# Optimization experiments

Measured on AMD Instinct MI355X. Metric: run time of the kernel, lower is better.

## Reference

```python
import math
import jax, jax.numpy as jnp
from jax import lax

D_MODEL = 1024
BATCH = 4
SEQ = 8192
DEPTH = 2

GRID_W = 64
CTX_LEN = 256
HEAD_DIM = 64
N_Q_HEADS = 8
N_KV_HEADS = 4
GROUP = N_Q_HEADS // N_KV_HEADS
Q_W = N_Q_HEADS * HEAD_DIM
KV_W = N_KV_HEADS * HEAD_DIM
QKV_W = Q_W + 2 * KV_W
CONV_W = D_MODEL // 2
MIX_IN_W = QKV_W + 3 * CONV_W
MIX_OUT_W = Q_W + CONV_W
Q_BLOCK = 128
WINDOW = 128
ROPE_THETA = 10000.0
FILT_EMB = 33
FILT_WIDTH = 64
DECAY_TARGET = 1e-2
FAST_DECAY_PCT = 0.3
SLOW_DECAY_PCT = 1.5
DECAY_SHIFT = 0.05
D_FF = 2816
N_EVEN = (DEPTH + 1) // 2
N_ODD = DEPTH // 2
NEG_INF = -1e30
RMS_EPS = 1e-6


def rmsnorm(x, g):
    xf = x.astype(jnp.float32)
    xf = xf * lax.rsqrt(jnp.mean(xf * xf, axis=-1, keepdims=True) + RMS_EPS)
    return xf.astype(x.dtype) * g


def modulate(x, g, shift, scale):
    return rmsnorm(x, g) * (1 + scale) + shift


def dwconv3(x, w):
    xp = jnp.pad(x, ((0, 0), (1, 1), (0, 0)))
    return xp[:, :-2] * w[0] + xp[:, 1:-1] * w[1] + xp[:, 2:] * w[2]


def axial_angles(rows):
    row = jnp.repeat(jnp.arange(rows), GRID_W).astype(jnp.float32)
    col = jnp.tile(jnp.arange(GRID_W), rows).astype(jnp.float32)
    n_freq = HEAD_DIM // 4
    inv = ROPE_THETA ** (-jnp.arange(n_freq, dtype=jnp.float32) / n_freq)
    return row[:, None] * inv, col[:, None] * inv


def rope_half(x, ang):
    x1, x2 = jnp.split(x, 2, axis=-1)
    cos = jnp.cos(ang).astype(x.dtype)
    sin = jnp.sin(ang).astype(x.dtype)
    return jnp.concatenate([x1 * cos - x2 * sin, x1 * sin + x2 * cos], axis=-1)


def rope_2d(x, ang_row, ang_col):
    xr, xc = jnp.split(x, 2, axis=-1)
    return jnp.concatenate([rope_half(xr, ang_row), rope_half(xc, ang_col)], axis=-1)


def split_kv(z):
    b, s, _ = z.shape
    k = z[..., :KV_W].reshape(b, s, N_KV_HEADS, HEAD_DIM).transpose(0, 2, 1, 3)
    v = z[..., KV_W:].reshape(b, s, N_KV_HEADS, HEAD_DIM).transpose(0, 2, 1, 3)
    return k, v


def split_qkv(z):
    b, s, _ = z.shape
    q = z[..., :Q_W].reshape(b, s, N_KV_HEADS, GROUP, HEAD_DIM).transpose(0, 2, 3, 1, 4)
    k, v = split_kv(z[..., Q_W:QKV_W])
    return q, k, v


def merge_heads(o):
    b, h, g, s, d = o.shape
    return o.transpose(0, 3, 1, 2, 4).reshape(b, s, h * g * d)


def attend(q, k, v, sink=None):
    s = jnp.einsum('bhgqd,bhkd->bhgqk', q, k).astype(jnp.float32) * HEAD_DIM ** -0.5
    if sink is None:
        p = jax.nn.softmax(s, axis=-1)
    else:
        sk = jnp.broadcast_to(sink.astype(jnp.float32)[None, :, :, None, None], s.shape[:-1] + (1,))
        p = jax.nn.softmax(jnp.concatenate([s, sk], axis=-1), axis=-1)[..., :-1]
    return jnp.einsum('bhgqk,bhkd->bhgqd', p.astype(v.dtype), v)


def dense_block_attention(q, k, v, kc, vc):
    b, h, g, s, d = q.shape
    nb = s // Q_BLOCK
    kk = jnp.concatenate([k, kc], axis=2)
    vv = jnp.concatenate([v, vc], axis=2)
    qb = q.reshape(b, h, g, nb, Q_BLOCK, d).transpose(3, 0, 1, 2, 4, 5)
    out = lax.map(lambda qblk: attend(qblk, kk, vv), qb)
    return out.transpose(1, 2, 3, 0, 4, 5).reshape(b, h, g, s, d)


def banded_attention(q, k, v, kc, vc, sink):
    b, h, g, s, d = q.shape
    nb = s // Q_BLOCK
    qb = q.reshape(b, h, g, nb, Q_BLOCK, d)

    def band(t):
        tp = jnp.pad(t.reshape(b, h, nb, Q_BLOCK, d), ((0, 0), (0, 0), (1, 1), (0, 0), (0, 0)))
        return jnp.concatenate([tp[:, :, :-2], tp[:, :, 1:-1], tp[:, :, 2:]], axis=3)

    kb, vb = band(k), band(v)
    scale = HEAD_DIM ** -0.5
    s_loc = jnp.einsum('bhgnqd,bhnkd->bhgnqk', qb, kb).astype(jnp.float32) * scale
    s_ctx = jnp.einsum('bhgnqd,bhkd->bhgnqk', qb, kc).astype(jnp.float32) * scale
    blk = jnp.arange(nb)[:, None, None]
    qi = blk * Q_BLOCK + jnp.arange(Q_BLOCK)[None, :, None]
    kj = (blk - 1) * Q_BLOCK + jnp.arange(3 * Q_BLOCK)[None, None, :]
    ok = (jnp.abs(kj - qi) <= WINDOW) & (kj >= 0) & (kj < s)
    s_loc = jnp.where(ok, s_loc, NEG_INF)
    sk = jnp.broadcast_to(sink.astype(jnp.float32)[None, :, :, None, None, None], s_loc.shape[:-1] + (1,))
    p = jax.nn.softmax(jnp.concatenate([s_loc, s_ctx, sk], axis=-1), axis=-1).astype(v.dtype)
    n_loc = 3 * Q_BLOCK
    o = (jnp.einsum('bhgnqk,bhnkd->bhgnqd', p[..., :n_loc], vb)
         + jnp.einsum('bhgnqk,bhkd->bhgnqd', p[..., n_loc:-1], vc))
    return o.reshape(b, h, g, s, d)


def implicit_filter(n, w1, b1, w2, b2, w3, b3, w4, freq):
    t01 = jnp.linspace(0.0, 1.0, n, dtype=jnp.float32)[:, None]
    bands = (FILT_EMB - 1) // 2
    w = 2.0 * math.pi * jnp.arange(n, dtype=jnp.float32)[:, None] / n
    f = jnp.linspace(1e-4, bands - 1, bands, dtype=jnp.float32)[None, :]
    feats = jnp.concatenate([t01, jnp.cos(f * w), -jnp.sin(f * w)], axis=-1)
    hid = jnp.sin(freq * (feats @ w1 + b1))
    hid = jnp.sin(freq * (hid @ w2 + b2))
    hid = jnp.sin(freq * (hid @ w3 + b3))
    hf = (hid @ w4).astype(jnp.float32)
    deltas = jnp.abs(jnp.linspace(math.log(DECAY_TARGET) / SLOW_DECAY_PCT,
                                  math.log(DECAY_TARGET) / FAST_DECAY_PCT, CONV_W, dtype=jnp.float32))
    window = jnp.exp(-t01 * deltas) + DECAY_SHIFT
    h_fwd = hf[:, :CONV_W] * window
    h_bwd = hf[:, CONV_W:] * window
    k = jnp.concatenate([h_fwd, jnp.zeros((1, CONV_W), jnp.float32), h_bwd[:0:-1]], axis=0)
    return k / jnp.sum(jnp.abs(k), axis=0, keepdims=True)


def hyena(z, conv_w, conv_b, w1, b1, w2, b2, w3, b3, w4, freq, bias_d):
    n = z.shape[1]
    z = dwconv3(z, conv_w) + conv_b
    x0, x1, v = jnp.split(z, 3, axis=-1)
    k = implicit_filter(n, w1, b1, w2, b2, w3, b3, w4, freq)
    u = (v * x1).astype(jnp.float32)
    y = jnp.fft.irfft(jnp.fft.rfft(u, n=2 * n, axis=1) * jnp.fft.rfft(k, n=2 * n, axis=0)[None],
                      n=2 * n, axis=1)[:, :n]
    y = y + u * bias_d
    return (y * x0.astype(jnp.float32)).astype(z.dtype)


def short_conv_mixer(z, conv_w):
    bg, cg, xv = jnp.split(z, 3, axis=-1)
    return bg * dwconv3(cg * xv, conv_w)


def conv_ffn(h, w_up, conv_w, conv_b, w_down):
    a, v = jnp.split(h @ w_up, 2, axis=-1)
    a = dwconv3(a, conv_w) + conv_b
    return (jax.nn.gelu(a) * v) @ w_down


def setup_inputs(seed: int = 0) -> dict:
    key = jax.random.key(seed)
    keys = iter(jax.random.split(key, 40))

    def nrm(shape, scale):
        return jax.random.normal(next(keys), shape, jnp.float32) * scale

    def gain(shape):
        return 1.0 + nrm(shape, 0.02)

    return {
        'x': nrm((BATCH, SEQ, D_MODEL), 1.0),
        'c': nrm((BATCH, D_MODEL), 1.0),
        'ctx': nrm((BATCH, CTX_LEN, D_MODEL), 1.0),
        'c_ctx': nrm((D_MODEL,), 1.0),
        'ada_w': nrm((DEPTH, D_MODEL, 6 * D_MODEL), 0.5 * D_MODEL ** -0.5),
        'ada_b': nrm((DEPTH, 6 * D_MODEL), 0.01),
        'norm_mix': gain((DEPTH, D_MODEL)),
        'norm_ffn': gain((DEPTH, D_MODEL)),
        'mix_w_in': nrm((DEPTH, D_MODEL, MIX_IN_W), D_MODEL ** -0.5),
        'mix_w_out': nrm((DEPTH, MIX_OUT_W, D_MODEL), MIX_OUT_W ** -0.5),
        'attn_q_norm': gain((DEPTH, HEAD_DIM)),
        'attn_k_norm': gain((DEPTH, HEAD_DIM)),
        'swa_sink': nrm((N_ODD, N_Q_HEADS), 0.5),
        'hy_conv_w': nrm((N_EVEN, 3, 3 * CONV_W), 3 ** -0.5),
        'hy_conv_b': nrm((N_EVEN, 3 * CONV_W), 0.01),
        'hy_w1': nrm((N_EVEN, FILT_EMB, FILT_WIDTH), FILT_EMB ** -0.5),
        'hy_b1': nrm((N_EVEN, FILT_WIDTH), 0.1),
        'hy_w2': nrm((N_EVEN, FILT_WIDTH, FILT_WIDTH), FILT_WIDTH ** -0.5),
        'hy_b2': nrm((N_EVEN, FILT_WIDTH), 0.1),
        'hy_w3': nrm((N_EVEN, FILT_WIDTH, FILT_WIDTH), FILT_WIDTH ** -0.5),
        'hy_b3': nrm((N_EVEN, FILT_WIDTH), 0.1),
        'hy_w4': nrm((N_EVEN, FILT_WIDTH, 2 * CONV_W), FILT_WIDTH ** -0.5),
        'hy_freq': gain((N_EVEN, FILT_WIDTH)),
        'hy_bias_d': nrm((N_EVEN, CONV_W), 1.0),
        'sc_conv_w': nrm((N_ODD, 3, CONV_W), 3 ** -0.5),
        'ffn_w_up': nrm((DEPTH, D_MODEL, 2 * D_FF), D_MODEL ** -0.5),
        'ffn_conv_w': nrm((DEPTH, 3, D_FF), 3 ** -0.5),
        'ffn_conv_b': nrm((DEPTH, D_FF), 0.01),
        'ffn_w_down': nrm((DEPTH, D_FF, D_MODEL), D_FF ** -0.5),
    }


def reference(x, c, ctx, c_ctx, ada_w, ada_b, norm_mix, norm_ffn, mix_w_in, mix_w_out,
              attn_q_norm, attn_k_norm, swa_sink, hy_conv_w, hy_conv_b, hy_w1, hy_b1, hy_w2, hy_b2,
              hy_w3, hy_b3, hy_w4, hy_freq, hy_bias_d, sc_conv_w, ffn_w_up, ffn_conv_w, ffn_conv_b,
              ffn_w_down):
    rows = x.shape[1] // GRID_W
    ang_r, ang_c = axial_angles(rows)
    xc = ctx
    for i in range(DEPTH):
        last = i == DEPTH - 1
        j = i // 2
        mod = jax.nn.silu(c) @ ada_w[i] + ada_b[i]
        mod_c = jax.nn.silu(c_ctx) @ ada_w[i] + ada_b[i]
        sh1, sc1, g1, sh2, sc2, g2 = [m[:, None, :] for m in jnp.split(mod, 6, axis=-1)]
        sh1c, sc1c, g1c, sh2c, sc2c, g2c = jnp.split(mod_c, 6, axis=-1)
        w_in = mix_w_in[i]

        h = modulate(x, norm_mix[i], sh1, sc1)
        z = h @ w_in
        q, k, v = split_qkv(z)
        q = rope_2d(rmsnorm(q, attn_q_norm[i]), ang_r, ang_c)
        k = rope_2d(rmsnorm(k, attn_k_norm[i]), ang_r, ang_c)

        hc = modulate(xc, norm_mix[i], sh1c, sc1c)
        if last:
            kc, vc = split_kv(hc @ w_in[:, Q_W:QKV_W])
        else:
            zc = hc @ w_in
            qc, kc, vc = split_qkv(zc)
            qc = rmsnorm(qc, attn_q_norm[i])
        kc = rmsnorm(kc, attn_k_norm[i])

        if i % 2 == 0:
            hy_args = (hy_conv_w[j], hy_conv_b[j], hy_w1[j], hy_b1[j], hy_w2[j], hy_b2[j],
                       hy_w3[j], hy_b3[j], hy_w4[j], hy_freq[j], hy_bias_d[j])
            o_attn = dense_block_attention(q, k, v, kc, vc)
            o_conv = hyena(z[..., QKV_W:], *hy_args)
            if not last:
                oc_attn = attend(qc, kc, vc)
                oc_conv = hyena(zc[..., QKV_W:], *hy_args)
        else:
            sink = swa_sink[j].reshape(N_KV_HEADS, GROUP)
            o_attn = banded_attention(q, k, v, kc, vc, sink)
            o_conv = short_conv_mixer(z[..., QKV_W:], sc_conv_w[j])
            if not last:
                oc_attn = attend(qc, kc, vc, sink)
                oc_conv = short_conv_mixer(zc[..., QKV_W:], sc_conv_w[j])

        y = jnp.concatenate([merge_heads(o_attn), o_conv], axis=-1) @ mix_w_out[i]
        x = x + g1 * y
        x = x + g2 * conv_ffn(modulate(x, norm_ffn[i], sh2, sc2),
                              ffn_w_up[i], ffn_conv_w[i], ffn_conv_b[i], ffn_w_down[i])
        if not last:
            yc = jnp.concatenate([merge_heads(oc_attn), oc_conv], axis=-1) @ mix_w_out[i]
            xc = xc + g1c * yc
# ... rest of the reference not shown
```

## Files before the change

### kernel.hip

```cpp
#include <hip/hip_runtime.h>
#include <hip/hip_cooperative_groups.h>
#include <hip/hip_bf16.h>
#include <cstdio>
#include <cstdint>
#include <cmath>
namespace cg = cooperative_groups;
namespace pg8 {
#define PG8_LAS __attribute__((address_space(3)))
typedef unsigned short bf16_t;
typedef short bf16x8 __attribute__((ext_vector_type(8)));
typedef float f32x4 __attribute__((ext_vector_type(4)));
typedef unsigned u32x4 __attribute__((ext_vector_type(4)));
constexpr int BM = 256, BK = 64, HALF = 128, HTB = HALF * BK * 2  , STAGE_BYTES = 8 * HTB, NXCD = 8, WGM = 8;

__host__ __device__ __forceinline__ int lds_byte(int r, int c) { const int st = (r >> 4) * 2 + (c >> 5), rr = r & 15, cc = c & 31, ob = rr * 64 + cc * 2; return st * 1024 + (ob ^ (((ob >> 9) & 1) << 5)); }
__host__ __device__ __forceinline__ void stage_rc(int b, int& R, int& C) { const int st = b / 1024, sb = b % 1024, swz = sb ^ (((sb >> 9) & 1) << 5); R = (st >> 1) * 16 + swz / 64; C = (st & 1) * 32 + (swz % 64) / 2; }
__host__ __device__ __forceinline__ int perm32(int rho) { const int n = rho >> 4, i = rho & 15; return 8 * (i >> 2) + 4 * n + (i & 3); }

struct Unit { int pm, pn; };
struct Gemm { const bf16_t* A; const bf16_t* Bt; int M, N, K; };

struct StaticOrder {
    int nM, nN, nwg, G, c;
    __host__ __device__ void init(int M, int N, int G_, int c_) { nM = M / BM; nN = N / BM; nwg = nM * nN; G = G_; c = c_; }
// ... 328 lines not shown
  if(hi==0)wsf[32+r32]=l_reg;asm volatile("s_waitcnt lgkmcnt(0)":::"memory");
  float rli[16];
  #pragma unroll
  for(int r=0;r<16;++r)rli[r]=__builtin_amdgcn_rcpf(wsf[32+crow(r,hi)]);
  bf16*Ow=Orows+(long)(wid*QBLK)*OP;
  { bf16*stg=(bf16*)(shm+LDS_OST)+wid*2048;
    #pragma unroll
    for(int r=0;r<16;++r){const int orow=crow(r,hi);
      #pragma unroll
      for(int d0=0;d0<2;++d0)stg[orow*64+d0*32+r32]=__float2bfloat16(o[d0][r]*rli[r]);}
    asm volatile("s_waitcnt lgkmcnt(0)":::"memory");
    #pragma unroll
    for(int i=0;i<4;++i){const int row=i*8+(lane>>3),ch=lane&7; const u32x4 v=*(const u32x4*)(stg+row*64+ch*8); ATTN_STORE16(Ow+(long)row*OP+ch*8,v);} }
  asm volatile("s_waitcnt lgkmcnt(0)\n\ts_barrier":::"memory");
  #undef DMA_K
  #undef DMA_V
  #undef CMASK
  #undef START
  #undef RESC
  #undef ROT
}
constexpr int ATTN_LDS_BYTES=LDS_BYTES;
#undef SBAR
#undef WAIT_BAR
}

#define LAS __attribute__((address_space(3)))
typedef unsigned short bf16;
typedef unsigned v4u __attribute__((ext_vector_type(4)));
typedef float f32x4 __attribute__((ext_vector_type(4)));

constexpr int DM = 1024, NBATCH = 4, SEQ = 8192, CTXL = 256;
constexpr int ML = NBATCH * SEQ, MC = NBATCH * CTXL, MT = ML + MC;
constexpr int ZW = 2560, FF = 2816, FF2 = 5632, CW = 512, NFFT = 16384;
constexpr int NTHR = 512;
constexpr size_t MiB = 1u << 20;
constexpr size_t WS_MOD = 0;
constexpr size_t WS_TW = 256 * 1024;
constexpr size_t WS_ROPE = 320 * 1024;
constexpr size_t WS_FSUMC = 384 * 1024;
constexpr size_t WS_BAR = 448 * 1024;
constexpr size_t WS_FSUM = 1 * MiB;
constexpr size_t WS_KC = 2 * MiB;
constexpr size_t WS_UC = 3 * MiB;
constexpr size_t WS_WB = 5 * MiB;
constexpr size_t WB_IN = 0, WB_OUT = 5 * MiB, WB_UP = 7 * MiB, WB_DOWN = 18 * MiB, WB_LAYER = 23 * MiB + 512 * 1024;
constexpr size_t WS_XC = 52 * MiB;
constexpr size_t WS_XN = 56 * MiB;
constexpr size_t WS_Z = 122 * MiB;
constexpr size_t WS_OC = 287 * MiB;
constexpr size_t WS_UT = 353 * MiB;
constexpr size_t WS_KF = 417 * MiB;
constexpr size_t WS_AV = 122 * MiB;
constexpr size_t WS_G = 309 * MiB;
constexpr size_t WS_END = 481 * MiB;
constexpr int LDS_BYTES = 147456;

__device__ __forceinline__ unsigned f2bf(float f) { unsigned u = __builtin_bit_cast(unsigned, f); return (u + 0x7fffu + ((u >> 16) & 1u)) >> 16; }
__device__ __forceinline__ unsigned pk2(float lo, float hi) { return f2bf(lo) | (f2bf(hi) << 16); }
__device__ __forceinline__ float bflo(unsigned w) { return __builtin_bit_cast(float, w << 16); }
__device__ __forceinline__ float bfhi(unsigned w) { return __builtin_bit_cast(float, w & 0xffff0000u); }
__device__ __forceinline__ void unpack8(const v4u w, float* f) { f[0] = bflo(w.x); f[1] = bfhi(w.x); f[2] = bflo(w.y); f[3] = bfhi(w.y); f[4] = bflo(w.z); f[5] = bfhi(w.z); f[6] = bflo(w.w); f[7] = bfhi(w.w); }
__device__ __forceinline__ v4u pack8(const float* f) { v4u o; o.x = pk2(f[0], f[1]); o.y = pk2(f[2], f[3]); o.z = pk2(f[4], f[5]); o.w = pk2(f[6], f[7]); return o; }
__device__ __forceinline__ float wave_sum(float v) {
#pragma unroll
    for (int o = 1; o < 64; o <<= 1) v += __shfl_xor(v, o);
    return v;
}

struct EpiStoreBf16 {
    static constexpr bool PERM = true, AFTER_DRAIN = false;
    bf16* O; int ldc;
    __device__ __forceinline__ void operator()(const pg8::f32x4 (&acc)[2][2][4][2], const pg8::Unit& u, int wr, int wc, int fr, int fq) const {
        const int row0 = u.pm * 256 + wr * 64 + fr, col0 = u.pn * 256 + wc * 32 + 8 * fq;
#pragma unroll
        for (int ai = 0; ai < 2; ++ai)
#pragma unroll
            for (int m = 0; m < 4; ++m) { bf16* rowp = O + (size_t)(row0 + ai * 128 + m * 16) * ldc + col0;
#pragma unroll
                for (int bj = 0; bj < 2; ++bj) { const pg8::f32x4 v0 = acc[ai][bj][m][0], v1 = acc[ai][bj][m][1]; v4u w;
                    w.x = pg8::cvt_pk_bf16(v0[0], v0[1]); w.y = pg8::cvt_pk_bf16(v0[2], v0[3]); w.z = pg8::cvt_pk_bf16(v1[0], v1[1]); w.w = pg8::cvt_pk_bf16(v1[2], v1[3]);
                    *(v4u*)(rowp + bj * 128) = w; } }
    }
};
struct EpiRes {
    static constexpr bool PERM = true, AFTER_DRAIN = false;
    const float* srcL; float* dstL; const float* srcC; float* dstC; const float* gate; int pm0;
    __device__ __forceinline__ void operator()(const pg8::f32x4 (&acc)[2][2][4][2], const pg8::Unit& u, int wr, int wc, int fr, int fq) const {
        const int pm = u.pm + pm0; const float* src; float* dst; const float* g; int rbase;
        if (pm < 128) { src = srcL; dst = dstL; g = gate + (pm >> 5) * 6144; rbase = pm * 256; } else { src = srcC; dst = dstC; g = gate + 4 * 6144; rbase = (pm - 128) * 256; }
        const int row0 = rbase + wr * 64 + fr, col0 = u.pn * 256 + wc * 32 + 8 * fq;
        f32x4 gv[2][2];
#pragma unroll
        for (int bj = 0; bj < 2; ++bj)
#pragma unroll
            for (int n = 0; n < 2; ++n) gv[bj][n] = *(const f32x4*)(g + col0 + bj * 128 + 4 * n);
#pragma unroll
        for (int ai = 0; ai < 2; ++ai)
#pragma unroll
            for (int m = 0; m < 4; ++m) { const size_t p = (size_t)(row0 + ai * 128 + m * 16) * DM + col0;
#pragma unroll
                for (int bj = 0; bj < 2; ++bj)
#pragma unroll
                    for (int n = 0; n < 2; ++n) { f32x4 v = *(const f32x4*)(src + p + bj * 128 + 4 * n); v = v + gv[bj][n] * acc[ai][bj][m][n]; *(f32x4*)(dst + p + bj * 128 + 4 * n) = v; } }
    }
};

__device__ __forceinline__ void transpose_item(const float* W, int K, int N, bf16* WT, int kb, int nb, int rbase, LAS float* scr, int lane) {
    const int k0 = 64 * kb, n0 = 32 * nb;
#pragma unroll 8
    for (int i = 0; i < 32; ++i) { const int kk = 2 * i + (lane >> 5); scr[kk * 33 + (lane & 31)] = W[(size_t)(k0 + kk) * N + n0 + (lane & 31)]; }
    asm volatile("s_waitcnt lgkmcnt(0)" ::: "memory");
    const int c = lane & 7;
#pragma unroll
    for (int j = 0; j < 4; ++j) { const int n = (lane >> 3) + 8 * j; const LAS float* s = scr + (8 * c) * 33 + n;
        v4u o; o.x = pk2(s[0 * 33], s[1 * 33]); o.y = pk2(s[2 * 33], s[3 * 33]); o.z = pk2(s[4 * 33], s[5 * 33]); o.w = pk2(s[6 * 33], s[7 * 33]);
        *(v4u*)(WT + (size_t)(rbase + n) * K + k0 + 8 * c) = o; }
    asm volatile("s_waitcnt lgkmcnt(0)" ::: "memory");
}
constexpr int TI_IN = 16 * 80, TI_OUT = 16 * 32, TI_UP = 16 * 176, TI_DOWN = 44 * 32, TI_LAYER = TI_IN + TI_OUT + TI_UP + TI_DOWN;
__device__ __forceinline__ void p0_weights(const float* w_in, const float* w_out, const float* w_up, const float* w_down, unsigned char* wb, LAS float* scr, int gw, int ngw, int lane) {
    for (int it = gw; it < 2 * TI_LAYER; it += ngw) {
        const int l = it / TI_LAYER; int r = it % TI_LAYER; unsigned char* base = wb + (size_t)l * WB_LAYER;
        if (r < TI_IN) { transpose_item(w_in + (size_t)l * DM * ZW, DM, ZW, (bf16*)(base + WB_IN), r / 80, r % 80, 32 * (r % 80), scr, lane); continue; } r -= TI_IN;
        if (r < TI_OUT) { transpose_item(w_out + (size_t)l * DM * DM, DM, DM, (bf16*)(base + WB_OUT), r / 32, r % 32, 32 * (r % 32), scr, lane); continue; } r -= TI_OUT;
        if (r < TI_UP) { const int nb = r % 176, n0 = 32 * nb; const int m = n0 < FF ? n0 : n0 - FF; const int rb = (m / 128) * 256 + (n0 < FF ? 0 : 128) + (m % 128);
            transpose_item(w_up + (size_t)l * DM * FF2, DM, FF2, (bf16*)(base + WB_UP), r / 176, nb, rb, scr, lane); continue; } r -= TI_UP;
        transpose_item(w_down + (size_t)l * FF * DM, FF, DM, (bf16*)(base + WB_DOWN), r / 32, r % 32, 32 * (r % 32), scr, lane);
    }
}
__device__ __forceinline__ void p0_mod_item(const float* c, const float* c_ctx, const float* ada_w, const float* ada_b, float* mod, LAS float* L, int item, int tid) {
    const int l = item / 96, n0 = (item % 96) * 64, wave = tid >> 6, lane = tid & 63;
    LAS float* sl = L; LAS float* red = L + 5 * 1024;
    for (int i = tid; i < 5 * 1024; i += NTHR) { const int r = i >> 10, k = i & 1023; const float v = r < 4 ? c[r * 1024 + k] : c_ctx[k]; sl[i] = v / (1.f + expf(-v)); }
    __syncthreads();
    float acc[5] = {0.f, 0.f, 0.f, 0.f, 0.f};
    const float* w = ada_w + (size_t)l * DM * 6144 + n0 + lane;
#pragma unroll 8
    for (int k = wave * 128; k < wave * 128 + 128; ++k) { const float wv = w[(size_t)k * 6144];
#pragma unroll
        for (int r = 0; r < 5; ++r) acc[r] += sl[r * 1024 + k] * wv; }
#pragma unroll
    for (int r = 0; r < 5; ++r) red[(wave * 5 + r) * 64 + lane] = acc[r];
    __syncthreads();
    if (tid < 320) { const int r = tid >> 6; float s = 0.f;
#pragma unroll
        for (int w8 = 0; w8 < 8; ++w8) s += red[(w8 * 5 + r) * 64 + lane];
        mod[(size_t)(l * 5 + r) * 6144 + n0 + lane] = s + ada_b[l * 6144 + n0 + lane]; }
    __syncthreads();
}
template <bool CTXF>
__device__ __forceinline__ void p0_filter_item(const float* w1, const float* b1, const float* w2, const float* b2, const float* w3, const float* b3, const float* w4, const float* freq,
                                               float* KT, float* FS, LAS float* L, int chunk, int tid) {
    constexpr int n = CTXF ? 256 : 8192; const int t0 = chunk * 32;
    LAS float* feats = L; LAS float* h1 = L + 32 * 36; LAS float* h2 = h1 + 2048; LAS float* h3 = h2 + 2048; LAS float* T = L + 8192;
    for (int i = tid; i < 32 * 33; i += NTHR) { const int tap = i / 33, e = i % 33, t = t0 + tap; float val;
        if (e == 0) val = (float)t / (float)(n - 1);
        else { const int j = (e - 1) & 15; const float f = 1e-4f + (float)j * ((15.0f - 1e-4f) / 15.0f); float sn, cs; sincospif(f * (2.0f * (float)t / (float)n), &sn, &cs); val = e <= 16 ? cs : -sn; }
        feats[tap * 36 + e] = val; }
    __syncthreads();
// ... 12 lines not shown
#pragma unroll
      for (int i = 0; i < 4; ++i) s4[i] = b2[jb + 16 * i];
#pragma unroll 4
      for (int e = 0; e < 64; ++e) { const float fv = h1[tap4 * 64 + e];
#pragma unroll
          for (int i = 0; i < 4; ++i) s4[i] += fv * w2[e * 64 + jb + 16 * i]; }
#pragma unroll
      for (int i = 0; i < 4; ++i) h2[tap4 * 64 + jb + 16 * i] = sinf(freq[jb + 16 * i] * s4[i]); }
    __syncthreads();
    { float s4[4];
#pragma unroll
      for (int i = 0; i < 4; ++i) s4[i] = b3[jb + 16 * i];
#pragma unroll 4
      for (int e = 0; e < 64; ++e) { const float fv = h2[tap4 * 64 + e];
#pragma unroll
          for (int i = 0; i < 4; ++i) s4[i] += fv * w3[e * 64 + jb + 16 * i]; }
#pragma unroll
      for (int i = 0; i < 4; ++i) h3[tap4 * 64 + jb + 16 * i] = sinf(freq[jb + 16 * i] * s4[i]); }
    __syncthreads();
    float af[32], ab[32];
#pragma unroll
    for (int t = 0; t < 32; ++t) { af[t] = 0.f; ab[t] = 0.f; }
#pragma unroll 2
    for (int k = 0; k < 64; ++k) { const float wa = w4[k * 1024 + tid], wb = w4[k * 1024 + 512 + tid];
#pragma unroll
        for (int t = 0; t < 32; ++t) { const float h = h3[t * 64 + k]; af[t] += h * wa; ab[t] += h * wb; } }
    const float delta = 3.0701134573253944f + (float)tid * (12.280453829301577f / 511.f);
    float sf = 0.f, sb = 0.f;
#pragma unroll
    for (int t = 0; t < 32; ++t) { const float t01 = (float)(t0 + t) * (1.0f / (float)(n - 1)); const float win = __expf(-t01 * delta) + 0.05f;
        af[t] *= win; ab[t] *= win; sf += fabsf(af[t]); if (t0 + t > 0) sb += fabsf(ab[t]); }
    FS[chunk * 1024 + tid] = sf; FS[chunk * 1024 + 512 + tid] = sb;
    const int wave = tid >> 6, lane = tid & 63, cc = lane >> 5, tp = lane & 31, tt = t0 + tp;
#pragma unroll
    for (int t = 0; t < 32; ++t) T[tid * 33 + t] = af[t];
    __syncthreads();
#pragma unroll 1
    for (int cp = 0; cp < 32; ++cp) { const int c = wave * 64 + 2 * cp + cc; const float v = T[c * 33 + tp];
        if (CTXF) KT[(size_t)(255 + tt) * 512 + c] = v; else KT[(size_t)c * NFFT + tt] = v; }
    __syncthreads();
#pragma unroll
    for (int t = 0; t < 32; ++t) T[tid * 33 + t] = ab[t];
    __syncthreads();
#pragma unroll 1
    for (int cp = 0; cp < 32; ++cp) { const int c = wave * 64 + 2 * cp + cc; const float v = T[c * 33 + tp];
        if (tt > 0) { if (CTXF) KT[(size_t)(255 - tt) * 512 + c] = v; else KT[(size_t)c * NFFT + NFFT - tt] = v; } }
    if (!CTXF && chunk == 0) KT[(size_t)tid * NFFT + 8192] = 0.f;
    __syncthreads();
}

typedef float f32x2v __attribute__((ext_vector_type(2)));
constexpr int FFT_LDS_ELEMS = NFFT + NFFT / 32;
__device__ __forceinline__ int pidx(int i) { return i + (i >> 5); }
template <int S, int LOGR, bool INV>
__device__ __forceinline__ void fft_super(LAS f32x2v* buf, const f32x2v* __restrict__ TW, int tid) {
    constexpr int R = 1 << LOGR, BS = NFFT >> S, STR = BS / R, NG = NFFT / R;
    for (int g = tid; g < NG; g += NTHR) {
        const int lo = g % STR, hi = g / STR, base = hi * BS + lo;
        f32x2v x[R];
#pragma unroll
        for (int m = 0; m < R; ++m) x[m] = buf[pidx(base + m * STR)];
#pragma unroll
        for (int qq = 0; qq < LOGR; ++qq) {
            const int q = INV ? LOGR - 1 - qq : qq; const int bit = 1 << (LOGR - 1 - q);
#pragma unroll
            for (int m = 0; m < R; ++m) if (!(m & bit)) {
                const int j = (m & (bit - 1)) * STR + lo;
                const f32x2v w = TW[j << (S + q)];
                const f32x2v a = x[m], b = x[m + bit];
                if (!INV) { const f32x2v d = a - b; x[m] = a + b; x[m + bit] = (f32x2v){d.x * w.x - d.y * w.y, d.x * w.y + d.y * w.x}; }
                else { const f32x2v t = (f32x2v){b.x * w.x + b.y * w.y, b.y * w.x - b.x * w.y}; x[m] = a + t; x[m + bit] = a - t; }
            }
        }
#pragma unroll
        for (int m = 0; m < R; ++m) buf[pidx(base + m * STR)] = x[m];
    }
    __syncthreads();
}
__device__ __forceinline__ void fft_fwd(LAS f32x2v* buf, const f32x2v* TW, int tid) { fft_super<0, 4, false>(buf, TW, tid); fft_super<4, 4, false>(buf, TW, tid); fft_super<8, 4, false>(buf, TW, tid); fft_super<12, 2, false>(buf, TW, tid); }
__device__ __forceinline__ void fft_inv(LAS f32x2v* buf, const f32x2v* TW, int tid) { fft_super<12, 2, true>(buf, TW, tid); fft_super<8, 4, true>(buf, TW, tid); fft_super<4, 4, true>(buf, TW, tid); fft_super<0, 4, true>(buf, TW, tid); }

__device__ __forceinline__ void filter_fft_item(const float* KT, const float* FS, f32x2v* KF, const f32x2v* TW, LAS f32x2v* buf, LAS float* misc, int c, int tid) {
    const f32x4* src = (const f32x4*)(KT + (size_t)c * NFFT);
    for (int i = tid; i < NFFT / 4; i += NTHR) { const f32x4 v = src[i];
#pragma unroll
        for (int k = 0; k < 4; ++k) buf[pidx(4 * i + k)] = (f32x2v){v[k], 0.f}; }
    if (tid < 64) { float s = 0.f;
#pragma unroll
        for (int k = 0; k < 4; ++k) { const int ch = tid * 4 + k; s += FS[ch * 1024 + c] + FS[ch * 1024 + 512 + c]; }
        s = wave_sum(s); if (tid == 0) misc[0] = 1.f / (s * (float)NFFT); }
    __syncthreads();
    fft_fwd(buf, TW, tid);
    const float sc = misc[0]; f32x2v* dst = KF + (size_t)c * NFFT;
    for (int i = tid; i < NFFT; i += NTHR) dst[i] = buf[pidx(i)] * sc;
    __syncthreads();
}
__device__ __forceinline__ void conv_fft_item(float* UT, const f32x2v* KF, const f32x2v* TW, const float* bias_d, LAS f32x2v* buf, int item, int tid) {
    const int p = item >> 9, c = item & 511;
    f32x4* u0 = (f32x4*)(UT + ((size_t)(2 * p) * CW + c) * SEQ); f32x4* u1 = (f32x4*)(UT + ((size_t)(2 * p + 1) * CW + c) * SEQ);
    for (int i = tid; i < SEQ / 4; i += NTHR) { const f32x4 a = u0[i], b = u1[i];
#pragma unroll
        for (int k = 0; k < 4; ++k) { buf[pidx(4 * i + k)] = (f32x2v){a[k], b[k]}; buf[pidx(SEQ + 4 * i + k)] = (f32x2v){0.f, 0.f}; } }
    __syncthreads();
    fft_fwd(buf, TW, tid);
    const f32x2v* kf = KF + (size_t)c * NFFT;
    for (int i = tid; i < NFFT; i += NTHR) { const f32x2v k = kf[i], v = buf[pidx(i)]; buf[pidx(i)] = (f32x2v){v.x * k.x - v.y * k.y, v.x * k.y + v.y * k.x}; }
    __syncthreads();
    fft_inv(buf, TW, tid);
    const float bd = bias_d[c];
    for (int i = tid; i < SEQ / 4; i += NTHR) { f32x4 a = u0[i], b = u1[i];
#pragma unroll
        for (int k = 0; k < 4; ++k) { const f32x2v y = buf[pidx(4 * i + k)]; a[k] = y.x + a[k] * bd; b[k] = y.y + b[k] * bd; }
        u0[i] = a; u1[i] = b; }
    __syncthreads();
}

__device__ __forceinline__ void modulate_rows(const float* srcL, const float* srcC, const float* g, const float* mod  , int shoff, bf16* XN, int row_lo, int row_hi, int gw, int ngw, int lane) {
    for (int row = row_lo + gw; row < row_hi; row += ngw) {
        const float* src; const float* mr;
        if (row < ML) { src = srcL + (size_t)row * DM; mr = mod + (row >> 13) * 6144; } else { src = srcC + (size_t)(row - ML) * DM; mr = mod + 4 * 6144; }
        const f32x4* xr = (const f32x4*)src + lane; f32x4 v[4]; float ss = 0.f;
#pragma unroll
        for (int j = 0; j < 4; ++j) { v[j] = xr[64 * j]; ss += (v[j].x * v[j].x + v[j].y * v[j].y) + (v[j].z * v[j].z + v[j].w * v[j].w); }
        const float rinv = 1.0f / sqrtf(wave_sum(ss) * (1.f / DM) + 1e-6f);
        unsigned long long* o8 = (unsigned long long*)(XN + (size_t)row * DM) + lane;
#pragma unroll
// ... 206 lines not shown
            __builtin_amdgcn_fence(__ATOMIC_RELEASE, "agent");
            asm volatile("s_waitcnt vmcnt(0)" ::: "memory");
            const unsigned og = xb_add(&bar[XB_TOP], 1u);
            const unsigned tg = og / nx;
            if (og + 1u == (tg + 1u) * nx) xb_add(&bar[XB_TOPGEN], 1u);
            else XB_SPIN(xb_ld(&bar[XB_TOPGEN]) == tg, bar);
            __builtin_amdgcn_fence(__ATOMIC_ACQUIRE, "agent");
            xb_add(&bar[XB_XGEN(b.x)], 1u);
            asm volatile("s_waitcnt vmcnt(0)" ::: "memory");
        } else {
            XB_SPIN(xb_ld(&bar[XB_XGEN(b.x)]) == gen, bar);
            __builtin_amdgcn_fence(__ATOMIC_ACQUIRE, "agent");
            asm volatile("s_waitcnt vmcnt(0)" ::: "memory");
        }
    }
    __syncthreads();
}


struct Args { const float* in[29]; float* out; unsigned char* ws; };
enum { I_X = 0, I_C, I_CTX, I_CCTX, I_ADAW, I_ADAB, I_NMIX, I_NFFN, I_WIN, I_WOUT, I_QN, I_KN, I_SINK, I_HCW, I_HCB, I_HW1, I_HB1, I_HW2, I_HB2, I_HW3, I_HB3, I_HW4, I_HFREQ, I_HBIASD, I_SCW, I_WUP, I_FCW, I_FCB, I_WDOWN };

#ifndef PHMASK
#define PHMASK 0xffffffffu
#endif
#define PH(n) ((PHMASK >> (n)) & 1u)
#ifndef DBL
#define DBL 0
#endif
#define REP(b) for (int rep_ = 0; rep_ < (((DBL >> (b)) & 1) ? 2 : 1); ++rep_)
#define GSYNC() do { xcd_barrier(xbar); if (DBL & 1) xcd_barrier(xbar); } while (0)
typedef const float* const __attribute__((address_space(4))) * kargp_t;
#define IDS() int tid = threadIdx.x; asm volatile("" : "+v"(tid)); const int lane = tid & 63, wave = __builtin_amdgcn_readfirstlane(tid >> 6); int bx = blockIdx.x; asm volatile("" : "+s"(bx)); \
    const int gw = bx * 8 + wave, G = gridDim.x, ngw = G * 8; (void)lane; (void)gw; (void)wave; (void)ngw; \
    unsigned long long kb_ = (unsigned long long)__builtin_amdgcn_kernarg_segment_ptr(); asm volatile("" : "+s"(kb_)); const kargp_t KA = (kargp_t)kb_; \
    unsigned char* const ws = (unsigned char*)KA[30]; float* const OUT = (float*)KA[29]; (void)ws; (void)OUT; \
    const bool last = layer == 1; (void)last
#define IN(i) (KA[i])
#define P_MOD ((float*)(ws + WS_MOD))
#define P_TW ((f32x2v*)(ws + WS_TW))
#define P_ROPE ((f32x2v*)(ws + WS_ROPE))
#define P_FSUMC ((float*)(ws + WS_FSUMC))
#define P_FSUM ((float*)(ws + WS_FSUM))
#define P_KC ((float*)(ws + WS_KC))
#define P_UC ((float*)(ws + WS_UC))
#define P_XC ((float*)(ws + WS_XC))
#define P_XN ((bf16*)(ws + WS_XN))
#define P_Z ((bf16*)(ws + WS_Z))
#define P_OC ((bf16*)(ws + WS_OC))
#define P_UT ((float*)(ws + WS_UT))
#define P_KF ((f32x2v*)(ws + WS_KF))
#define P_AV ((bf16*)(ws + WS_AV))
#define P_G ((bf16*)(ws + WS_G))
#define P_MODL (P_MOD + (size_t)layer * 5 * 6144)
#define P_WB (ws + WS_WB + (size_t)layer * WB_LAYER)
#define RES_L (last ? (const float*)OUT : IN(I_X))
#define RES_C (last ? (const float*)P_XC : IN(I_CTX))
__global__ void __launch_bounds__(NTHR, 2) hfb_fwd(Args a) {
    extern __shared__ __attribute__((aligned(16))) unsigned char lds[];
    cg::grid_group grid = cg::this_grid();
    LAS unsigned char* L = (LAS unsigned char*)lds;
    (void)a;
    volatile LAS unsigned* xst = (volatile LAS unsigned*)(L + LDS_BYTES - 64);
    if (threadIdx.x < 2) xst[threadIdx.x] = 0u;
    __syncthreads();
    XcdBarrier xbar;
    { unsigned long long kb0 = (unsigned long long)__builtin_amdgcn_kernarg_segment_ptr(); unsigned char* ws0 = (unsigned char*)((kargp_t)kb0)[30]; xbar = xcd_barrier_post((unsigned*)(ws0 + WS_BAR), xst); }
    { const int layer = 0; IDS(); if (PH(0)) p0_weights(IN(I_WIN), IN(I_WOUT), IN(I_WUP), IN(I_WDOWN), ws + WS_WB, (LAS float*)(L + wave * 16384), gw, ngw, lane);
      __syncthreads(); }
    { const int layer = 0; IDS(); if (PH(1)) for (int it = bx; it < 192 + 20 + 264; it += G) {
        if (it < 192) p0_mod_item(IN(I_C), IN(I_CCTX), IN(I_ADAW), IN(I_ADAB), P_MOD, (LAS float*)L, it, tid);
        else if (it < 208) { const int k = (it - 192) * NTHR + tid; float s, c; sincospif(2.0f * (float)k / (float)NFFT, &s, &c); P_TW[k] = (f32x2v){c, -s}; }
        else if (it < 212) { const int e = (it - 208) * NTHR + tid, pos = e >> 4, f = e & 15; const float inv_pi = exp2f(-(float)f * 0.8304820237218406f) * 0.3183098861837907f; float sn, cs; sincospif((float)pos * inv_pi, &sn, &cs); P_ROPE[e] = (f32x2v){cs, sn}; }
        else if (it < 212 + 256) p0_filter_item<false>(IN(I_HW1), IN(I_HB1), IN(I_HW2), IN(I_HB2), IN(I_HW3), IN(I_HB3), IN(I_HW4), IN(I_HFREQ), P_UT, P_FSUM, (LAS float*)L, it - 212, tid);
        else p0_filter_item<true>(IN(I_HW1), IN(I_HB1), IN(I_HW2), IN(I_HB2), IN(I_HW3), IN(I_HB3), IN(I_HW4), IN(I_HFREQ), P_KC, P_FSUMC, (LAS float*)L, it - 468, tid);
    } }
    grid.sync();

#pragma unroll 1
    for (int layer = 0; layer < 2; ++layer) {
        { IDS(); if (PH(2)) if (!last) REP(2) for (int c = bx; c < CW; c += G) filter_fft_item(P_UT, P_FSUM, P_KF, P_TW, (LAS f32x2v*)L, (LAS float*)(L + FFT_LDS_ELEMS * 8), c, tid);
          if (PH(3)) REP(3) modulate_rows(RES_L, RES_C, IN(I_NMIX) + layer * DM, P_MODL, 0, P_XN, 0, MT, gw, ngw, lane); }
        GSYNC();
        { IDS(); if (PH(4)) REP(6) { pg8::Gemm g{P_XN, (const bf16*)(P_WB + WB_IN), MT, ZW, DM}; pg8::StaticOrder S; S.init(MT, ZW, G, bx); EpiStoreBf16 E{P_Z, ZW};
          pg8::gemm_phase<EpiStoreBf16, pg8::StaticOrder, true, true>(L, g, S, E); } }
        GSYNC();
        { IDS(); if (PH(5)) qk_norm_rope(P_Z, IN(I_QN) + layer * 64, IN(I_KN) + layer * 64, P_ROPE, bx, G, tid);
          if (PH(6)) { if (!last) hyena_pre(P_Z, IN(I_HCW), IN(I_HCB), P_OC, P_UT, P_UC, (LAS float*)L, bx, G, tid);
                       else short_conv(P_Z, IN(I_SCW), P_OC, bx, G, tid); } }
        GSYNC();
        if (layer == 0) {
            { IDS(); if (PH(7)) for (int it = bx; it < 1024; it += G) conv_fft_item(P_UT, P_KF, P_TW, IN(I_HBIASD), (LAS f32x2v*)L, it, tid);
              if (PH(8)) for (int it = bx; it < 1024; it += G) ctx_conv_item(P_KC, P_FSUMC, P_UC, IN(I_HBIASD), P_OC, it, tid);
              __syncthreads(); }
            { IDS(); const int vcu = (G % 8 == 0) ? (bx % 8) * (G / 8) + bx / 8 : bx;
              if (PH(9)) REP(1) for (int i = 0; i < 5; ++i) {
                const int u = i * 256 + vcu; if (i == 4 && vcu >= 32) break;
                const attn_body::bf16* Zb = (const attn_body::bf16*)P_Z; attn_body::bf16* Ob = (attn_body::bf16*)P_OC;
                int b, h, NT; size_t qrow, lrow;
                if (i < 4) { const int bh = u >> 5, qb = u & 31; b = bh >> 3; h = bh & 7; qrow = (size_t)b * SEQ + qb * 256; lrow = (size_t)b * SEQ; NT = 4 + SEQ / 64; }
                else { b = vcu >> 3; h = vcu & 7; qrow = (size_t)ML + b * CTXL; lrow = qrow; NT = 4; }
                const int kvh = h >> 1; const size_t crow = (size_t)ML + b * CTXL;
                attn_body::attn_unit<8, false>(Zb + qrow * ZW + h * 64, Zb + crow * ZW + 512 + kvh * 64, Zb + lrow * ZW + 512 + kvh * 64, Zb + crow * ZW + 768 + kvh * 64, Zb + lrow * ZW + 768 + kvh * 64,
                                               Ob + qrow * DM + h * 64, NT, 0, 0, 0.f, (char*)lds);
              } }
        } else {
            { IDS(); const int vcu = (G % 8 == 0) ? (bx % 8) * (G / 8) + bx / 8 : bx;
              if (PH(10)) for (int i = 0; i < 4; ++i) {
                const int u = i * 256 + vcu, bh = u >> 5, qb = u & 31, b = bh >> 3, h = bh & 7, kvh = h >> 1;
                const int q0 = qb * 256, klo = q0 - 128 < 0 ? 0 : q0 - 128, khi = q0 + 384 > SEQ ? SEQ : q0 + 384;
                const size_t qrow = (size_t)b * SEQ + q0, crow = (size_t)ML + b * CTXL, lrow = (size_t)b * SEQ + klo;
                const attn_body::bf16* Zb = (const attn_body::bf16*)P_Z; attn_body::bf16* Ob = (attn_body::bf16*)P_OC;
                attn_body::attn_unit<8, true>(Zb + qrow * ZW + h * 64, Zb + crow * ZW + 512 + kvh * 64, Zb + lrow * ZW + 512 + kvh * 64, Zb + crow * ZW + 768 + kvh * 64, Zb + lrow * ZW + 768 + kvh * 64,
                                              Ob + qrow * DM + h * 64, 4 + (khi - klo) / 64, q0, klo, IN(I_SINK)[h] * 1.4426950408889634f, (char*)lds);
              } }
        }
        GSYNC();
        if (layer == 0) { { IDS(); if (PH(11)) hyena_post(P_UT, P_OC, (LAS float*)L, bx, G, tid); } GSYNC(); }
        { IDS(); const int mrows = last ? ML : MT;
          if (PH(12)) { pg8::Gemm g{P_OC, (const bf16*)(P_WB + WB_OUT), mrows, DM, DM}; pg8::StaticOrder S; S.init(mrows, DM, G, bx);
          EpiRes E{RES_L, OUT, RES_C, P_XC, P_MODL + 2 * 1024, 0};
          pg8::gemm_phase<EpiRes, pg8::StaticOrder, true, true>(L, g, S, E); } }
        GSYNC();
        { IDS(); const int mrows = last ? ML : MT; if (PH(13)) REP(3) modulate_rows(OUT, P_XC, IN(I_NFFN) + layer * DM, P_MODL, 3 * 1024, P_XN, 0, mrows, gw, ngw, lane); }
        GSYNC();
#pragma unroll 1
        for (int half = 0; half < 2; ++half) {
#define HALF_GEOM() const int mrows = last ? ML : MT; const int t_lo = half * 64, t_hi = half == 0 ? 64 : mrows / 256, nrows = (t_hi - t_lo) * 256, row0 = t_lo * 256; (void)row0
            { IDS(); HALF_GEOM(); if (PH(14)) REP(4) { pg8::Gemm g{P_XN + (size_t)row0 * DM, (const bf16*)(P_WB + WB_UP), nrows, FF2, DM}; pg8::StaticOrder S; S.init(nrows, FF2, G, bx); EpiStoreBf16 E{P_AV, FF2};
              pg8::gemm_phase<EpiStoreBf16, pg8::StaticOrder, true, true>(L, g, S, E); } }
            GSYNC();
            { IDS(); HALF_GEOM(); if (PH(15)) REP(5) ffn_gate(P_AV, P_G, IN(I_FCW) + (size_t)layer * 3 * FF, IN(I_FCB) + (size_t)layer * FF, row0, nrows, bx, G, tid); }
            GSYNC();
            { IDS(); HALF_GEOM(); if (PH(16)) { pg8::Gemm g{P_G, (const bf16*)(P_WB + WB_DOWN), nrows, DM, FF}; pg8::StaticOrder S; S.init(nrows, DM, G, bx);
              EpiRes E{OUT, OUT, P_XC, P_XC, P_MODL + 5 * 1024, t_lo};
              pg8::gemm_phase<EpiRes, pg8::StaticOrder, true, true>(L, g, S, E); } }
            if (!(layer == 1 && half == 1)) GSYNC();
        }
    }
}

extern "C" void kernel_launch(void* const* d_in, const int* in_sizes, int n_in, void* d_out, int out_size, void* d_ws, size_t ws_size, hipStream_t stream) {
    static int grid = 0;
    if (grid == 0) {
        if (n_in != 29 || out_size != ML * DM || ws_size < WS_END) { fprintf(stderr, "kernel_launch: unexpected shapes (n_in %d, out %d, ws %zu < %zu)\n", n_in, out_size, ws_size, (size_t)WS_END); grid = -1; return; }
        int dev = 0, cus = 0, per_cu = 0;
        hipGetDevice(&dev); hipDeviceGetAttribute(&cus, hipDeviceAttributeMultiprocessorCount, dev);
        if (hipFuncSetAttribute((const void*)hfb_fwd, hipFuncAttributeMaxDynamicSharedMemorySize, LDS_BYTES) != hipSuccess) { fprintf(stderr, "kernel_launch: hipFuncSetAttribute failed\n"); grid = -1; return; }
        if (hipOccupancyMaxActiveBlocksPerMultiprocessor(&per_cu, (const void*)hfb_fwd, NTHR, LDS_BYTES) != hipSuccess || per_cu < 1) { fprintf(stderr, "kernel_launch: occupancy query says %d\n", per_cu); per_cu = 1; }
        (void)hipGetLastError();
        grid = cus;
    }
    if (grid < 0) return;
    if (hipMemsetAsync((char*)d_ws + WS_BAR, 0, XCD_BAR_WORDS * 4, stream) != hipSuccess) { fprintf(stderr, "kernel_launch: memset of the barrier words failed\n"); return; }
    Args a{};
    for (int i = 0; i < 29; ++i) a.in[i] = (const float*)d_in[i];
    a.out = (float*)d_out; a.ws = (unsigned char*)d_ws;
    void* args[] = {&a};
    hipError_t e = hipLaunchCooperativeKernel((const void*)hfb_fwd, dim3(grid), dim3(NTHR), args, LDS_BYTES, stream);
    if (e != hipSuccess) fprintf(stderr, "cooperative launch failed: %s (grid %d)\n", hipGetErrorString(e), grid);
}
```

Baseline: 3.969 ms.

## Fuse FFN depthwise conv and GELU gate into up-projection GEMM epilogue

The FFN up-projection GEMM epilogue now applies the 3-tap depthwise conv, bias, GELU and value gating directly in registers. It uses DPP lane rotations to reach neighbouring rows and writes the bf16 gated output. Rows at 64-row block edges are stashed in fp32 side buffers and finished in a small fixup pass. This removes the bf16 round-trip of the wide up-projection output and the separate gate phase, and collapses the two-half FFN loop into single full-size phases with fewer grid syncs. Separately, the FFT butterflies are templated so twiddles come from compile-time constants and repeated squaring instead of per-butterfly table loads, and GELU switches to a fast sigmoid-based approximation.

```diff
diff --git a/kernel.hip b/kernel.hip
--- a/kernel.hip
+++ b/kernel.hip
@@ -404,7 +404,9 @@
 constexpr size_t WS_UT = 353 * MiB;
 constexpr size_t WS_KF = 417 * MiB;
 constexpr size_t WS_AV = 122 * MiB;
-constexpr size_t WS_G = 309 * MiB;
+constexpr size_t WS_G = 122 * MiB;
+constexpr size_t WS_EA = 304 * MiB;
+constexpr size_t WS_EV = 327 * MiB;
 constexpr size_t WS_END = 481 * MiB;
 constexpr int LDS_BYTES = 147456;
 
@@ -458,6 +460,63 @@
     }
 };
 
+__device__ __forceinline__ float gelu_fast(float x) { const float u = x + 0.044715f * x * x * x; return x * __builtin_amdgcn_rcpf(1.f + __builtin_amdgcn_exp2f(-2.302208198f * u)); }
+__device__ __forceinline__ float dpp_ror1(float v) { return __builtin_bit_cast(float, __builtin_amdgcn_update_dpp(0, __builtin_bit_cast(int, v), 0x121, 0xf, 0xf, false)); }
+__device__ __forceinline__ float dpp_rol1(float v) { return __builtin_bit_cast(float, __builtin_amdgcn_update_dpp(0, __builtin_bit_cast(int, v), 0x12F, 0xf, 0xf, false)); }
+struct EpiGate {
+    static constexpr bool PERM = true, AFTER_DRAIN = false;
+    bf16* G; float* EA; float* EV; const float* cw; const float* cb;
+    __device__ __forceinline__ void operator()(const pg8::f32x4 (&acc)[2][2][4][2], const pg8::Unit& u, int wr, int wc, int fr, int fq) const {
+        const int jcol = u.pn * 128 + wc * 32 + 8 * fq;
+        f32x4 w0[2], w1[2], w2[2], bb[2];
+#pragma unroll
+        for (int n = 0; n < 2; ++n) { w0[n] = *(const f32x4*)(cw + jcol + 4 * n); w1[n] = *(const f32x4*)(cw + FF + jcol + 4 * n); w2[n] = *(const f32x4*)(cw + 2 * FF + jcol + 4 * n); bb[n] = *(const f32x4*)(cb + jcol + 4 * n); }
+#pragma unroll
+        for (int ai = 0; ai < 2; ++ai) {
+            const int row_b = u.pm * 256 + ai * 128 + wr * 64, blk = row_b >> 6;
+#pragma unroll
+            for (int m = 0; m < 4; ++m) {
+                float o[8];
+#pragma unroll
+                for (int n = 0; n < 2; ++n)
+#pragma unroll
+                    for (int j = 0; j < 4; ++j) {
+                        const float cur = acc[ai][0][m][n][j];
+                        float up = dpp_ror1(cur), dn = dpp_rol1(cur);
+                        if (m > 0) { const float t = dpp_ror1(acc[ai][0][m - 1][n][j]); up = fr == 0 ? t : up; }
+                        if (m < 3) { const float t = dpp_rol1(acc[ai][0][m + 1][n][j]); dn = fr == 15 ? t : dn; }
+                        o[4 * n + j] = gelu_fast(w0[n][j] * up + w1[n][j] * cur + w2[n][j] * dn + bb[n][j]) * acc[ai][1][m][n][j];
+                    }
+                const int rb = 16 * m + fr;
+                if (rb >= 1 && rb <= 62) *(v4u*)(G + (size_t)(row_b + rb) * FF + jcol) = pack8(o);
+                if ((m == 0 && fr < 2) || (m == 3 && fr > 13)) {
+                    const int slot = m == 0 ? fr : fr - 12;
+                    float* ea = EA + ((size_t)blk * 4 + slot) * FF + jcol;
+                    *(f32x4*)ea = acc[ai][0][m][0]; *(f32x4*)(ea + 4) = acc[ai][0][m][1];
+                    if (slot == 0 || slot == 3) { float* ev = EV + ((size_t)blk * 2 + (slot == 3 ? 1 : 0)) * FF + jcol; *(f32x4*)ev = acc[ai][1][m][0]; *(f32x4*)(ev + 4) = acc[ai][1][m][1]; }
+                }
+            }
+        }
+    }
+};
+__device__ __forceinline__ void ffn_fixup(bf16* G, const float* EA, const float* EV, const float* cw, const float* cb, int nblk64, int gtid, int gthreads) {
+    const int total = nblk64 * 2 * (FF / 4);
+    for (int idx = gtid; idx < total; idx += gthreads) {
+        const int j = (idx % (FF / 4)) * 4, rs = idx / (FF / 4), sel = rs & 1, kb = rs >> 1;
+        const int row = kb * 64 + (sel ? 63 : 0); const bool lat = row < ML; const int tpos = lat ? (row & (SEQ - 1)) : ((row - ML) & (CTXL - 1)); const int slen = lat ? SEQ : CTXL;
+        const f32x4 zero = (f32x4){0.f, 0.f, 0.f, 0.f};
+        f32x4 up, cur, dn, v;
+        if (!sel) { up = tpos > 0 ? *(const f32x4*)(EA + ((size_t)(kb - 1) * 4 + 3) * FF + j) : zero; cur = *(const f32x4*)(EA + ((size_t)kb * 4 + 0) * FF + j); dn = *(const f32x4*)(EA + ((size_t)kb * 4 + 1) * FF + j); v = *(const f32x4*)(EV + ((size_t)kb * 2 + 0) * FF + j); }
+        else { up = *(const f32x4*)(EA + ((size_t)kb * 4 + 2) * FF + j); cur = *(const f32x4*)(EA + ((size_t)kb * 4 + 3) * FF + j); dn = tpos < slen - 1 ? *(const f32x4*)(EA + ((size_t)(kb + 1) * 4 + 0) * FF + j) : zero; v = *(const f32x4*)(EV + ((size_t)kb * 2 + 1) * FF + j); }
+        const f32x4 w0 = *(const f32x4*)(cw + j), w1 = *(const f32x4*)(cw + FF + j), w2 = *(const f32x4*)(cw + 2 * FF + j), bb = *(const f32x4*)(cb + j);
+        float o[4];
+#pragma unroll
+        for (int i = 0; i < 4; ++i) o[i] = gelu_fast(w0[i] * up[i] + w1[i] * cur[i] + w2[i] * dn[i] + bb[i]) * v[i];
+        unsigned long long pk = (unsigned long long)pk2(o[0], o[1]) | ((unsigned long long)pk2(o[2], o[3]) << 32);
+        *(unsigned long long*)(G + (size_t)row * FF + j) = pk;
+    }
+}
+
 __device__ __forceinline__ void transpose_item(const float* W, int K, int N, bf16* WT, int kb, int nb, int rbase, LAS float* scr, int lane) {
     const int k0 = 64 * kb, n0 = 32 * nb;
 #pragma unroll 8
@@ -576,26 +635,47 @@
 typedef float f32x2v __attribute__((ext_vector_type(2)));
 constexpr int FFT_LDS_ELEMS = NFFT + NFFT / 32;
 __device__ __forceinline__ int pidx(int i) { return i + (i >> 5); }
+__device__ __forceinline__ f32x2v cmulv(const f32x2v a, const f32x2v b) { return (f32x2v){a.x * b.x - a.y * b.y, a.x * b.y + a.y * b.x}; }
+template <int K16> __device__ __forceinline__ f32x2v e16() {
+    constexpr float C[8] = {1.0f, 0.92387953251128674f, 0.70710678118654752f, 0.38268343236508977f, 0.0f, -0.38268343236508977f, -0.70710678118654752f, -0.92387953251128674f};
+    constexpr float Sn[8] = {0.0f, 0.38268343236508977f, 0.70710678118654752f, 0.92387953251128674f, 1.0f, 0.92387953251128674f, 0.70710678118654752f, 0.38268343236508977f};
+    return (f32x2v){C[K16], -Sn[K16]};
+}
+template <int S, int LOGR, bool INV, int Q, int M>
+__device__ __forceinline__ void fft_bfly(f32x2v (&x)[1 << LOGR], const f32x2v (&bq)[LOGR]) {
+    constexpr int R = 1 << LOGR, BS = NFFT >> S, STR = BS / R, bit = 1 << (LOGR - 1 - Q);
+    if constexpr (M < R) {
+        if constexpr (!(M & bit)) {
+            constexpr int k16 = ((M & (bit - 1)) << Q) * (16 / R);
+            f32x2v w;
+            if constexpr (STR == 1) w = e16<k16>(); else if constexpr (k16 == 0) w = bq[Q]; else w = cmulv(bq[Q], e16<k16>());
+            const f32x2v a = x[M], b = x[M + bit];
+            if constexpr (!INV) { const f32x2v d = a - b; x[M] = a + b; x[M + bit] = cmulv(d, w); }
+            else { const f32x2v t = (f32x2v){b.x * w.x + b.y * w.y, b.y * w.x - b.x * w.y}; x[M] = a + t; x[M + bit] = a - t; }
+        }
+        fft_bfly<S, LOGR, INV, Q, M + 1>(x, bq);
+    }
+}
+template <int S, int LOGR, bool INV, int QQ>
+__device__ __forceinline__ void fft_substages(f32x2v (&x)[1 << LOGR], const f32x2v (&bq)[LOGR]) {
+    if constexpr (QQ < LOGR) { constexpr int Q = INV ? LOGR - 1 - QQ : QQ; fft_bfly<S, LOGR, INV, Q, 0>(x, bq); fft_substages<S, LOGR, INV, QQ + 1>(x, bq); }
+}
 template <int S, int LOGR, bool INV>
 __device__ __forceinline__ void fft_super(LAS f32x2v* buf, const f32x2v* __restrict__ TW, int tid) {
     constexpr int R = 1 << LOGR, BS = NFFT >> S, STR = BS / R, NG = NFFT / R;
+#pragma unroll
     for (int g = tid; g < NG; g += NTHR) {
         const int lo = g % STR, hi = g / STR, base = hi * BS + lo;
-        f32x2v x[R];
+        f32x2v x[R], bq[LOGR];
 #pragma unroll
         for (int m = 0; m < R; ++m) x[m] = buf[pidx(base + m * STR)];
-#pragma unroll
-        for (int qq = 0; qq < LOGR; ++qq) {
-            const int q = INV ? LOGR - 1 - qq : qq; const int bit = 1 << (LOGR - 1 - q);
-#pragma unroll
-            for (int m = 0; m < R; ++m) if (!(m & bit)) {
-                const int j = (m & (bit - 1)) * STR + lo;
-                const f32x2v w = TW[j << (S + q)];
-                const f32x2v a = x[m], b = x[m + bit];
-                if (!INV) { const f32x2v d = a - b; x[m] = a + b; x[m + bit] = (f32x2v){d.x * w.x - d.y * w.y, d.x * w.y + d.y * w.x}; }
-                else { const f32x2v t = (f32x2v){b.x * w.x + b.y * w.y, b.y * w.x - b.x * w.y}; x[m] = a + t; x[m + bit] = a - t; }
-            }
-        }
+        if constexpr (STR > 1) { bq[0] = TW[lo << S];
+#pragma unroll
+            for (int q = 1; q < LOGR; ++q) bq[q] = cmulv(bq[q - 1], bq[q - 1]); }
+        else {
+#pragma unroll
+            for (int q = 0; q < LOGR; ++q) bq[q] = (f32x2v){1.f, 0.f}; }
+        fft_substages<S, LOGR, INV, 0>(x, bq);
 #pragma unroll
         for (int m = 0; m < R; ++m) buf[pidx(base + m * STR)] = x[m];
     }
@@ -908,6 +988,8 @@
 #define P_KF ((f32x2v*)(ws + WS_KF))
 #define P_AV ((bf16*)(ws + WS_AV))
 #define P_G ((bf16*)(ws + WS_G))
+#define P_EA ((float*)(ws + WS_EA))
+#define P_EV ((float*)(ws + WS_EV))
 #define P_MODL (P_MOD + (size_t)layer * 5 * 6144)
 #define P_WB (ws + WS_WB + (size_t)layer * WB_LAYER)
 #define RES_L (last ? (const float*)OUT : IN(I_X))
@@ -980,19 +1062,18 @@
         GSYNC();
         { IDS(); const int mrows = last ? ML : MT; if (PH(13)) REP(3) modulate_rows(OUT, P_XC, IN(I_NFFN) + layer * DM, P_MODL, 3 * 1024, P_XN, 0, mrows, gw, ngw, lane); }
         GSYNC();
-#pragma unroll 1
-        for (int half = 0; half < 2; ++half) {
-#define HALF_GEOM() const int mrows = last ? ML : MT; const int t_lo = half * 64, t_hi = half == 0 ? 64 : mrows / 256, nrows = (t_hi - t_lo) * 256, row0 = t_lo * 256; (void)row0
-            { IDS(); HALF_GEOM(); if (PH(14)) REP(4) { pg8::Gemm g{P_XN + (size_t)row0 * DM, (const bf16*)(P_WB + WB_UP), nrows, FF2, DM}; pg8::StaticOrder S; S.init(nrows, FF2, G, bx); EpiStoreBf16 E{P_AV, FF2};
-              pg8::gemm_phase<EpiStoreBf16, pg8::StaticOrder, true, true>(L, g, S, E); } }
-            GSYNC();
-            { IDS(); HALF_GEOM(); if (PH(15)) REP(5) ffn_gate(P_AV, P_G, IN(I_FCW) + (size_t)layer * 3 * FF, IN(I_FCB) + (size_t)layer * FF, row0, nrows, bx, G, tid); }
-            GSYNC();
-            { IDS(); HALF_GEOM(); if (PH(16)) { pg8::Gemm g{P_G, (const bf16*)(P_WB + WB_DOWN), nrows, DM, FF}; pg8::StaticOrder S; S.init(nrows, DM, G, bx);
-              EpiRes E{OUT, OUT, P_XC, P_XC, P_MODL + 5 * 1024, t_lo};
-              pg8::gemm_phase<EpiRes, pg8::StaticOrder, true, true>(L, g, S, E); } }
-            if (!(layer == 1 && half == 1)) GSYNC();
-        }
+        { IDS(); const int mrows = last ? ML : MT;
+          if (PH(14)) REP(4) { pg8::Gemm g{P_XN, (const bf16*)(P_WB + WB_UP), mrows, FF2, DM}; pg8::StaticOrder S; S.init(mrows, FF2, G, bx);
+            EpiGate E{P_G, P_EA, P_EV, IN(I_FCW) + (size_t)layer * 3 * FF, IN(I_FCB) + (size_t)layer * FF};
+            pg8::gemm_phase<EpiGate, pg8::StaticOrder, true, true>(L, g, S, E); } }
+        GSYNC();
+        { IDS(); const int mrows = last ? ML : MT; if (PH(15)) ffn_fixup(P_G, P_EA, P_EV, IN(I_FCW) + (size_t)layer * 3 * FF, IN(I_FCB) + (size_t)layer * FF, mrows / 64, bx * NTHR + tid, G * NTHR); }
+        GSYNC();
+        { IDS(); const int mrows = last ? ML : MT;
+          if (PH(16)) { pg8::Gemm g{P_G, (const bf16*)(P_WB + WB_DOWN), mrows, DM, FF}; pg8::StaticOrder S; S.init(mrows, DM, G, bx);
+            EpiRes E{OUT, OUT, P_XC, P_XC, P_MODL + 5 * 1024, 0};
+            pg8::gemm_phase<EpiRes, pg8::StaticOrder, true, true>(L, g, S, E); } }
+        if (layer == 0) GSYNC();
     }
 }
 
```

After: 3.460 ms. 1.15x faster.
